# Kernel optimization log

Hardware: AMD Instinct MI355X
Metric: run time of the kernel (lower is better)

## Reference

```python
import jax, jax.numpy as jnp
from jax import lax

D_MODEL = 2048
BATCH = 4
SEQ = 4096
DEPTH = 4

GRID_W = 64
CTX_LEN = 256
N_MIXERS = 2
N_RET_LAYERS = (DEPTH + 1) // 2
N_MLA_LAYERS = DEPTH // 2

RET_HEADS = 8
RET_DK = D_MODEL // RET_HEADS
RET_DV = 2 * D_MODEL // RET_HEADS
RET_CHUNK = 128
RET_ROPE_BASE = 10000.0
GN_EPS = 1e-6

MLA_HEADS = 16
MLA_Q_LORA = 512
MLA_KV_LORA = 512
MLA_D_NOPE = 128
MLA_D_ROPE = 64
MLA_D_V = 128
MLA_Q_BLOCK = 128
MLA_SCALE = (MLA_D_NOPE + MLA_D_ROPE) ** -0.5
AXIAL_ROPE_BASE = 10000.0
RMS_EPS = 1e-6

FFN_HIDDEN = (((8 * D_MODEL + 2) // 3) + 255) // 256 * 256

DEEPNORM_ALPHA = (2 * DEPTH) ** 0.25
DEEPNORM_BETA = (8 * DEPTH) ** -0.25
LN_EPS = 1e-5


def layer_norm(x, g, b):
    xf = x.astype(jnp.float32)
    mu = jnp.mean(xf, axis=-1, keepdims=True)
    var = jnp.mean(jnp.square(xf - mu), axis=-1, keepdims=True)
    return ((xf - mu) * lax.rsqrt(var + LN_EPS) * g + b).astype(x.dtype)


def rms_norm(x, g):
    xf = x.astype(jnp.float32)
    return (xf * lax.rsqrt(jnp.mean(jnp.square(xf), axis=-1, keepdims=True) + RMS_EPS) * g).astype(x.dtype)


def rope_tables(pos, inv_freq):
    ang = pos.astype(jnp.float32)[:, None] * inv_freq[None, :]
    return jnp.cos(ang), jnp.sin(ang)


def apply_rope(x, cos, sin):
    x1, x2 = jnp.split(x, 2, axis=-1)
    c = cos[:, None, :]
    s = sin[:, None, :]
    return jnp.concatenate([x1 * c - x2 * s, x1 * s + x2 * c], axis=-1).astype(x.dtype)


def apply_rope_2d(x, row_cos, row_sin, col_cos, col_sin):
    xr, xc = jnp.split(x, 2, axis=-1)
    return jnp.concatenate([apply_rope(xr, row_cos, row_sin), apply_rope(xc, col_cos, col_sin)], axis=-1)


def modulation(cond, w, b):
    return jnp.split(jax.nn.silu(cond) @ w + b, 6, axis=-1)


def retention_chunkwise(q, k, v, log_gamma, s0):
    B, H, N, dk = q.shape
    dv = v.shape[-1]
    C = RET_CHUNK
    nc = N // C

    def to_chunks(t):
        return t.reshape(B, H, nc, C, t.shape[-1]).transpose(2, 0, 1, 3, 4)

    idx = jnp.arange(C, dtype=jnp.float32)
    diff = idx[:, None] - idx[None, :]
    intra = jnp.where(diff >= 0, jnp.exp(log_gamma[:, None, None] * jnp.maximum(diff, 0.0)), 0.0)
    q_dec = jnp.exp(log_gamma[:, None] * (idx + 1.0))[:, :, None]
    k_dec = jnp.exp(log_gamma[:, None] * (C - 1.0 - idx))[:, :, None]
    c_dec = jnp.exp(log_gamma * C)[:, None, None]

    def step(S, qkv):
        qc, kc, vc = qkv
        scores = jnp.einsum('bhid,bhjd->bhij', qc, kc) * intra
        o = jnp.einsum('bhij,bhjv->bhiv', scores, vc) + jnp.einsum('bhid,bhdv->bhiv', qc * q_dec, S)
        S = S * c_dec + jnp.einsum('bhjd,bhjv->bhdv', kc * k_dec, vc)
        return S, o

    S, o = lax.scan(step, s0, (to_chunks(q), to_chunks(k), to_chunks(v)))
    return o.transpose(1, 2, 0, 3, 4).reshape(B, H, N, dv), S


def head_group_norm(o):
    mu = jnp.mean(o, axis=-1, keepdims=True)
    var = jnp.mean(jnp.square(o - mu), axis=-1, keepdims=True)
    o = (o - mu) * lax.rsqrt(var + GN_EPS)
    B, H, N, dv = o.shape
    return o.transpose(0, 2, 1, 3).reshape(B, N, H * dv)


def retention_mixer(u_x, u_c, ret_cos, ret_sin, w_qkv, w_g, decay_logit, w_o, ctx_out):
    H, dk, dv = RET_HEADS, RET_DK, RET_DV

    def project(u):
        B, N, _ = u.shape
        q, k, v = jnp.split(u @ w_qkv, [H * dk, 2 * H * dk], axis=-1)
        return q.reshape(B, N, H, dk), k.reshape(B, N, H, dk) * (dk ** -0.5), v.reshape(B, N, H, dv)

    def heads_first(t):
        return t.astype(jnp.float32).transpose(0, 2, 1, 3)

    q_x, k_x, v_x = project(u_x)
    q_x = apply_rope(q_x, ret_cos, ret_sin)
    k_x = apply_rope(k_x, ret_cos, ret_sin)
    q_x, k_x, v_x = heads_first(q_x), heads_first(k_x), heads_first(v_x)
    q_c, k_c, v_c = project(u_c)
    q_c, k_c, v_c = heads_first(q_c), heads_first(k_c), heads_first(v_c)

    log_gamma = jax.nn.log_sigmoid(decay_logit.astype(jnp.float32))
    s0 = jnp.zeros((q_x.shape[0], H, dk, dv), jnp.float32)
    flip = lambda t: jnp.flip(t, axis=2)
    oc_f, sc_f = retention_chunkwise(q_c, k_c, v_c, log_gamma[0], s0)
    ox_f, _ = retention_chunkwise(q_x, k_x, v_x, log_gamma[0], sc_f)
    oc_b, sc_b = retention_chunkwise(flip(q_c), flip(k_c), flip(v_c), log_gamma[1], s0)
    ox_b, _ = retention_chunkwise(flip(q_x), flip(k_x), flip(v_x), log_gamma[1], sc_b)

    def combine(u, o_f, o_b):
        g_f, g_b = jnp.split(u @ w_g, 2, axis=-1)
        y = (jax.nn.silu(g_f) * head_group_norm(o_f).astype(u.dtype)
             + jax.nn.silu(g_b) * head_group_norm(o_b).astype(u.dtype))
        return y @ w_o

    y_x = combine(u_x, ox_f, flip(ox_b))
    y_c = combine(u_c, oc_f, flip(oc_b)) if ctx_out else None
    return y_x, y_c


def mla_attend(qn, qr, kn, kr, v):
    s = jnp.einsum('bqhd,bkhd->bhqk', qn, kn) + jnp.einsum('bqhd,bkd->bhqk', qr, kr)
    p = jax.nn.softmax(s.astype(jnp.float32) * MLA_SCALE, axis=-1)
    return jnp.einsum('bhqk,bkhd->bqhd', p.astype(v.dtype), v)


def mla_block_attention(qn, qr, kn, kr, v):
    B, N, H, _ = qn.shape
    nb = N // MLA_Q_BLOCK

    def blocks(t):
        return t.reshape(B, nb, MLA_Q_BLOCK, *t.shape[2:]).swapaxes(0, 1)

    o = lax.map(lambda qs: mla_attend(qs[0], qs[1], kn, kr, v), (blocks(qn), blocks(qr)))
    return o.swapaxes(0, 1).reshape(B, N, H, MLA_D_V)


def mla_mixer(u_x, u_c, row_cos, row_sin, col_cos, col_sin,
              w_dq, g_q, w_uq, w_dkv, g_kv, w_ukv, w_o, ctx_out):
    H, dn, dr, dv = MLA_HEADS, MLA_D_NOPE, MLA_D_ROPE, MLA_D_V

    def queries(u):
        B, N, _ = u.shape
        q = (rms_norm(u @ w_dq, g_q) @ w_uq).reshape(B, N, H, dn + dr)
        return q[..., :dn], q[..., dn:]

    def keys_values(u):
        B, N, _ = u.shape
        ckv = u @ w_dkv
        c_kv = rms_norm(ckv[..., :MLA_KV_LORA], g_kv)
        kr = ckv[..., MLA_KV_LORA:]
        kv = (c_kv @ w_ukv).reshape(B, N, H, dn + dv)
        return kv[..., :dn], kr, kv[..., dn:]

    qn_x, qr_x = queries(u_x)
    qr_x = apply_rope_2d(qr_x, row_cos, row_sin, col_cos, col_sin)
    kn_x, kr_x, v_x = keys_values(u_x)
    kr_x = apply_rope_2d(kr_x[:, :, None, :], row_cos, row_sin, col_cos, col_sin)[:, :, 0, :]
    kn_c, kr_c, v_c = keys_values(u_c)

    kn = jnp.concatenate([kn_x, kn_c], axis=1)
    kr = jnp.concatenate([kr_x, kr_c], axis=1)
    v = jnp.concatenate([v_x, v_c], axis=1)
    B, N, _ = u_x.shape
    o_x = mla_block_attention(qn_x, qr_x, kn, kr, v)
    y_x = o_x.reshape(B, N, H * dv) @ w_o
    y_c = None
    if ctx_out:
        qn_c, qr_c = queries(u_c)
        o_c = mla_attend(qn_c, qr_c, kn_c, kr_c, v_c)
        y_c = o_c.reshape(B, u_c.shape[1], H * dv) @ w_o
    return y_x, y_c


def swiglu(u, w_in, w_out):
    a, b = jnp.split(u @ w_in, 2, axis=-1)
    return (jax.nn.silu(a) * b) @ w_out


def setup_inputs(seed: int = 0) -> dict:
    key = jax.random.key(seed)
    ks = jax.random.split(key, 21)
    f32 = jnp.float32
    D, F = D_MODEL, FFN_HIDDEN

    def nrm(k, shape, scale):
        return jax.random.normal(k, shape, f32) * scale

    ret_qkv_w = 2 * RET_HEADS * RET_DK + RET_HEADS * RET_DV
    base_logit = jnp.log(2.0 ** (5.0 + jnp.arange(RET_HEADS, dtype=f32)) - 1.0)
    return {
        'x': nrm(ks[0], (BATCH, SEQ, D), 1.0),
        'c': nrm(ks[1], (BATCH, D), 1.0),
        'ctx': nrm(ks[2], (BATCH, CTX_LEN, D), 1.0),
        'c_ctx': nrm(ks[3], (D,), 1.0),
        'ada_w': nrm(ks[4], (DEPTH, D, 6 * D), 0.5 * D ** -0.5),
        'ada_b': nrm(ks[5], (DEPTH, 6 * D), 0.02),
        'ln_g': 1.0 + nrm(ks[6], (DEPTH, 2, D), 0.02),
        'ln_b': nrm(ks[7], (DEPTH, 2, D), 0.02),
        'ret_w_qkv': nrm(ks[8], (N_RET_LAYERS, D, ret_qkv_w), D ** -0.5),
        'ret_w_g': nrm(ks[9], (N_RET_LAYERS, D, 2 * RET_HEADS * RET_DV), D ** -0.5),
        'ret_decay_logit': base_logit + nrm(ks[10], (N_RET_LAYERS, 2, RET_HEADS), 0.1),
        'ret_w_o': nrm(ks[11], (N_RET_LAYERS, RET_HEADS * RET_DV, D), DEEPNORM_BETA * (RET_HEADS * RET_DV) ** -0.5),
        'mla_w_dq': nrm(ks[12], (N_MLA_LAYERS, D, MLA_Q_LORA), D ** -0.5),
        'mla_g_q': 1.0 + nrm(ks[13], (N_MLA_LAYERS, MLA_Q_LORA), 0.02),
        'mla_w_uq': nrm(ks[14], (N_MLA_LAYERS, MLA_Q_LORA, MLA_HEADS * (MLA_D_NOPE + MLA_D_ROPE)), MLA_Q_LORA ** -0.5),
        'mla_w_dkv': nrm(ks[15], (N_MLA_LAYERS, D, MLA_KV_LORA + MLA_D_ROPE), D ** -0.5),
        'mla_g_kv': 1.0 + nrm(ks[16], (N_MLA_LAYERS, MLA_KV_LORA), 0.02),
        'mla_w_ukv': nrm(ks[17], (N_MLA_LAYERS, MLA_KV_LORA, MLA_HEADS * (MLA_D_NOPE + MLA_D_V)), MLA_KV_LORA ** -0.5),
        'mla_w_o': nrm(ks[18], (N_MLA_LAYERS, MLA_HEADS * MLA_D_V, D), DEEPNORM_BETA * (MLA_HEADS * MLA_D_V) ** -0.5),
        'ffn_w_in': nrm(ks[19], (DEPTH, D, 2 * F), D ** -0.5),
        'ffn_w_out': nrm(ks[20], (DEPTH, F, D), DEEPNORM_BETA * F ** -0.5),
    }


def reference(x, c, ctx, c_ctx, ada_w, ada_b, ln_g, ln_b,
              ret_w_qkv, ret_w_g, ret_decay_logit, ret_w_o,
              mla_w_dq, mla_g_q, mla_w_uq, mla_w_dkv, mla_g_kv, mla_w_ukv, mla_w_o,
              ffn_w_in, ffn_w_out):
    N = x.shape[1]
    ROWS = N // GRID_W
    rows = jnp.repeat(jnp.arange(ROWS), GRID_W)
    cols = jnp.tile(jnp.arange(GRID_W), ROWS)
    t = jnp.arange(N)

    axial_dim = MLA_D_ROPE // 2
    axial_inv = AXIAL_ROPE_BASE ** (-jnp.arange(axial_dim // 2, dtype=jnp.float32) * 2.0 / axial_dim)
    row_cos, row_sin = rope_tables(rows, axial_inv)
    col_cos, col_sin = rope_tables(cols, axial_inv)
    ret_inv = RET_ROPE_BASE ** (-jnp.linspace(0.0, 1.0, RET_DK // 2, dtype=jnp.float32))
    ret_cos, ret_sin = rope_tables(t, ret_inv)

    h_x, h_c = x, ctx
    for i in range(DEPTH):
        ctx_out = i < DEPTH - 1
        sh_a, sc_a, g_a, sh_f, sc_f, g_f = [m[:, None, :] for m in modulation(c, ada_w[i], ada_b[i])]
        csh_a, csc_a, cg_a, csh_f, csc_f, cg_f = modulation(c_ctx, ada_w[i], ada_b[i])

        u_x = h_x * (1.0 + sc_a) + sh_a
        u_c = h_c * (1.0 + csc_a) + csh_a
        j = i // N_MIXERS
        if i % N_MIXERS == 0:
            y_x, y_c = retention_mixer(u_x, u_c, ret_cos, ret_sin, ret_w_qkv[j], ret_w_g[j],
                                       ret_decay_logit[j], ret_w_o[j], ctx_out)
# ... rest of the reference not shown
```

## Files before the change

kernel.hip:

```cpp
#include <hip/hip_runtime.h>
#include <cstdio>
#include <cstdint>
#define MK_LAUNCH_PER_PHASE 0
namespace pg8 {
#define PG8_LAS __attribute__((address_space(3)))
typedef unsigned short bf16_t;
typedef short bf16x8 __attribute__((ext_vector_type(8)));
typedef float f32x4 __attribute__((ext_vector_type(4)));
typedef unsigned u32x4 __attribute__((ext_vector_type(4)));
constexpr int BM = 256, BK = 64, HALF = 128, HTB = HALF * BK * 2  , STAGE_BYTES = 8 * HTB, NXCD = 8, WGM = 8;

__host__ __device__ __forceinline__ int lds_byte(int r, int c) { const int st = (r >> 4) * 2 + (c >> 5), rr = r & 15, cc = c & 31, ob = rr * 64 + cc * 2; return st * 1024 + (ob ^ (((ob >> 9) & 1) << 5)); }
__host__ __device__ __forceinline__ void stage_rc(int b, int& R, int& C) { const int st = b / 1024, sb = b % 1024, swz = sb ^ (((sb >> 9) & 1) << 5); R = (st >> 1) * 16 + swz / 64; C = (st & 1) * 32 + (swz % 64) / 2; }
__host__ __device__ __forceinline__ int perm32(int rho) { const int n = rho >> 4, i = rho & 15; return 8 * (i >> 2) + 4 * n + (i & 3); }

struct Unit { int pm, pn, k0, nt, ks; };
struct Gemm { const bf16_t* A; const bf16_t* Bt; int M, N, K; };

struct StaticOrder {
    int nM, nN, nwg, G, c;
    __host__ __device__ void init(int M, int N, int G_, int c_) { nM = M / BM; nN = N / BM; nwg = nM * nN; G = G_; c = c_; }
    __host__ __device__ bool next(int i, Unit& u) const {
        const long L = (long)i * G + c; if (L >= nwg) return false;
        int wgid = (int)L; { const int q = nwg / NXCD, r = nwg % NXCD, xcd = wgid % NXCD, off = wgid / NXCD; wgid = (xcd < r ? xcd * (q + 1) : r * (q + 1) + (xcd - r) * q) + off; }
// ... 434 lines not shown
};
__device__ __forceinline__ float rms_rstd(const float* p) { const f32x4 a = *(const f32x4*)p, b = *(const f32x4*)(p + 4); return rsqrtf(((a[0] + a[1]) + (a[2] + a[3]) + (b[0] + b[1]) + (b[2] + b[3])) * (1.0f / 512.0f) + RMS_EPS); }
struct EpiUKV {
    static constexpr bool PERM = true, AFTER_DRAIN = false;
    bf16 *KN, *VB; const float* ssq;
    __device__ __forceinline__ void operator()(AccRef acc, const pg8::Unit& u, int wr, int wc, int fr, int fq) const {
        const int row0 = u.pm * 256 + wr * 64 + fr, cw = u.pn * 128 + wc * 32 + 8 * fq;
#pragma unroll
        for (int ai = 0; ai < 2; ++ai)
#pragma unroll
            for (int m = 0; m < 4; ++m) { const int r = row0 + ai * 128 + m * 16; const float rs = rms_rstd(ssq + (size_t)r * 16 + 8);
#pragma unroll
                for (int bj = 0; bj < 2; ++bj) { const f32x4 v0 = acc[ai][bj][m][0] * rs, v1 = acc[ai][bj][m][1] * rs;
                    v4u w; w.x = cvt_pk_bf16(v0[0], v0[1]); w.y = cvt_pk_bf16(v0[2], v0[3]); w.z = cvt_pk_bf16(v1[0], v1[1]); w.w = cvt_pk_bf16(v1[2], v1[3]);
                    *(v4u*)((bj ? VB : KN) + (size_t)r * 2048 + cw) = w; } }
    }
};
struct EpiUQ {
    static constexpr bool PERM = true, AFTER_DRAIN = false;
    bf16* QB; const float* acs; const float* ssq;
    __device__ __forceinline__ void operator()(AccRef acc, const pg8::Unit& u, int wr, int wc, int fr, int fq) const {
        const int row0 = u.pm * 256 + wr * 64 + fr, tj = u.pm % 17; const bool isctx = (tj == 16); const int t0 = tj * 256 + wr * 64 + fr;
#pragma unroll
        for (int bj = 0; bj < 2; ++bj) { const int blk = 4 * u.pn + 2 * bj + (wc >> 1); const bool rope = ((blk % 3) == 2) && !isctx;
            const int col = u.pn * 256 + bj * 128 + wc * 32 + 8 * fq, p0 = 16 * (wc & 1) + 4 * fq;
#pragma unroll
            for (int ai = 0; ai < 2; ++ai)
#pragma unroll
                for (int m = 0; m < 4; ++m) { const int r = row0 + ai * 128 + m * 16, t = t0 + ai * 128 + m * 16; const float rs = rms_rstd(ssq + (size_t)r * 16);
                    f32x4 v0 = acc[ai][bj][m][0] * rs, v1 = acc[ai][bj][m][1] * rs;
                    if (rope) { const f32x4* cp = (const f32x4*)(acs + ((size_t)t * 32 + p0) * 2); const f32x4 c0 = cp[0], c1 = cp[1];
                        v0 = (f32x4){v0[0] * c0[0] - v0[1] * c0[1], v0[0] * c0[1] + v0[1] * c0[0], v0[2] * c0[2] - v0[3] * c0[3], v0[2] * c0[3] + v0[3] * c0[2]};
                        v1 = (f32x4){v1[0] * c1[0] - v1[1] * c1[1], v1[0] * c1[1] + v1[1] * c1[0], v1[2] * c1[2] - v1[3] * c1[3], v1[2] * c1[3] + v1[3] * c1[2]}; }
                    v4u w; w.x = cvt_pk_bf16(v0[0], v0[1]); w.y = cvt_pk_bf16(v0[2], v0[3]); w.z = cvt_pk_bf16(v1[0], v1[1]); w.w = cvt_pk_bf16(v1[2], v1[3]);
                    *(v4u*)(QB + (size_t)r * 3072 + col) = w; } }
    }
};

__device__ __forceinline__ int srccol(int mode, int n, int halfn) {
    if (mode == 1) { if (n >= 4096) return n; const int d = n & 255; return (n & ~255) + ((d & 1) ? 128 + (d >> 1) : (d >> 1)); }
    if (mode == 2) { const int t = n >> 8, r = n & 255; return (r < 128) ? t * 128 + r : halfn + t * 128 + (r - 128); }
    if (mode == 4) { const int h = n / 192, d = n - h * 192; if (d < 128) return n; const int p = d - 128, hf = p >> 5, dd = p & 31; return h * 192 + 128 + hf * 32 + ((dd & 1) ? 16 + (dd >> 1) : (dd >> 1)); }
    if (mode == 5) { const int hf = n >> 5, dd = n & 31; return 512 + hf * 32 + ((dd & 1) ? 16 + (dd >> 1) : (dd >> 1)); }
    return n;
}
struct CvtJob { const float* W; bf16* WT; int ldw, K, Nd, mode, halfn; const float* kscale; };
template <bool KS> __device__ __forceinline__ void transpose_item(const CvtJob& J, LAS float* scr, int item, int lane) {
    const int nblk = J.Nd / 32, kb = item / nblk, nb = item - kb * nblk, k0 = 64 * kb, n0 = 32 * nb;
    const int sc = srccol(J.mode, n0 + (lane & 31), J.halfn);
#pragma unroll
    for (int i = 0; i < 32; ++i) { const int kk = 2 * i + (lane >> 5); float w = J.W[(size_t)(k0 + kk) * J.ldw + sc]; if (KS) w *= J.kscale[k0 + kk]; scr[kk * 33 + (lane & 31)] = w; }
    LDS_WAIT(); asm volatile("" ::: "memory");
    const int c = lane & 7;
#pragma unroll
    for (int j = 0; j < 4; ++j) { const int n = (lane >> 3) + 8 * j; const LAS float* s = scr + (8 * c) * 33 + n;
        v4u o; o.x = cvt_pk_bf16(s[0 * 33], s[1 * 33]); o.y = cvt_pk_bf16(s[2 * 33], s[3 * 33]); o.z = cvt_pk_bf16(s[4 * 33], s[5 * 33]); o.w = cvt_pk_bf16(s[6 * 33], s[7 * 33]);
        *(v4u*)(J.WT + (size_t)(n0 + n) * J.K + k0 + 8 * c) = o; }
    LDS_WAIT(); asm volatile("" ::: "memory");
}

struct Args { const float* in[21]; float* out; unsigned char* ws; int ph_lo, ph_hi; };
enum { I_X = 0, I_C, I_CTX, I_CCTX, I_ADAW, I_ADAB, I_LNG, I_LNB, I_RWQKV, I_RWG, I_RDEC, I_RWO, I_MWDQ, I_MGQ, I_MWUQ, I_MWDKV, I_MGKV, I_MWUKV, I_MWO, I_FWIN, I_FWOUT };

__device__ __forceinline__ CvtJob cvt_job(const Args& a, int j) {
    unsigned char* ws = a.ws; CvtJob J; J.mode = 0; J.halfn = 0; J.kscale = nullptr;
    if (j < 6) { const int l = j / 3, k = j - 3 * l;
        if (k == 0) { J.W = a.in[I_RWQKV] + (size_t)l * 2048 * 8192; J.WT = (bf16*)(ws + WS_WQKV) + (size_t)l * 8192 * 2048; J.ldw = 8192; J.K = 2048; J.Nd = 8192; J.mode = 1; }
        else if (k == 1) { J.W = a.in[I_RWG] + (size_t)l * 2048 * 8192; J.WT = (bf16*)(ws + WS_WG) + (size_t)l * 8192 * 2048; J.ldw = 8192; J.K = 2048; J.Nd = 8192; J.mode = 2; J.halfn = 4096; }
        else { J.W = a.in[I_RWO] + (size_t)l * 4096 * 2048; J.WT = (bf16*)(ws + WS_WOR) + (size_t)l * 2048 * 4096; J.ldw = 2048; J.K = 4096; J.Nd = 2048; }
    } else if (j < 18) { const int jj = j - 6, l = jj / 6, k = jj - 6 * l; bf16* wd = (bf16*)(ws + WS_WD) + (size_t)l * 1280 * 2048;
        if (k == 0) { J.W = a.in[I_MWDQ] + (size_t)l * 2048 * 512; J.WT = wd; J.ldw = 512; J.K = 2048; J.Nd = 512; }
        else if (k == 1) { J.W = a.in[I_MWDKV] + (size_t)l * 2048 * 576; J.WT = wd + (size_t)512 * 2048; J.ldw = 576; J.K = 2048; J.Nd = 512; }
        else if (k == 2) { J.W = a.in[I_MWDKV] + (size_t)l * 2048 * 576; J.WT = wd + (size_t)1024 * 2048; J.ldw = 576; J.K = 2048; J.Nd = 64; J.mode = 5; }
        else if (k == 3) { J.W = a.in[I_MWUQ] + (size_t)l * 512 * 3072; J.WT = (bf16*)(ws + WS_WUQ) + (size_t)l * 3072 * 512; J.ldw = 3072; J.K = 512; J.Nd = 3072; J.mode = 4; J.kscale = a.in[I_MGQ] + (size_t)l * 512; }
        else if (k == 4) { J.W = a.in[I_MWUKV] + (size_t)l * 512 * 4096; J.WT = (bf16*)(ws + WS_WUKV) + (size_t)l * 4096 * 512; J.ldw = 4096; J.K = 512; J.Nd = 4096; J.kscale = a.in[I_MGKV] + (size_t)l * 512; }
        else { J.W = a.in[I_MWO] + (size_t)l * 2048 * 2048; J.WT = (bf16*)(ws + WS_WOM) + (size_t)l * 2048 * 2048; J.ldw = 2048; J.K = 2048; J.Nd = 2048; }
    } else { const int jj = j - 18, l = jj >> 1;
        if ((jj & 1) == 0) { J.W = a.in[I_FWIN] + (size_t)l * 2048 * 11264; J.WT = (bf16*)(ws + WS_WIN) + (size_t)l * 11264 * 2048; J.ldw = 11264; J.K = 2048; J.Nd = 11264; J.mode = 2; J.halfn = 5632; }
        else { J.W = a.in[I_FWOUT] + (size_t)l * 5632 * 2048; J.WT = (bf16*)(ws + WS_WOUT) + (size_t)l * 2048 * 5632; J.ldw = 2048; J.K = 5632; J.Nd = 2048; }
    }
    return J;
}
constexpr int N_CVT_JOBS = 26;
__host__ __device__ constexpr bool cvt_deferred(int j) { return !(j < 3 || j == 18 || j == 19); }
__host__ __device__ constexpr int def_job(int k) { return k < 6 ? 6 + k : k < 8 ? 20 + (k - 6) : k < 11 ? 3 + (k - 8) : k < 13 ? 22 + (k - 11) : k < 19 ? 12 + (k - 13) : 24 + (k - 19); }
constexpr int N_DEF_JOBS = 21, DEF_MLA = 512 + 512 + 64 + 768 + 1024 + 2048, DEF_FFN = 11264 + 5632, DEF_RET = 2 * 8192 + 4096;
constexpr int DEF_DL0 = DEF_MLA + DEF_FFN, DEF_DL1 = DEF_DL0 + DEF_RET + DEF_FFN, DEF_DL2 = DEF_DL1 + DEF_MLA + DEF_FFN;
constexpr int N_DEF_ITEMS = DEF_DL2;

__device__ __forceinline__ bool def_resolve(const Args& a, int idx, int lim, CvtJob& J, int& it) {
    if (idx >= lim) return false;
    int cum = 0;
    for (int k = 0; k < N_DEF_JOBS; ++k) { const CvtJob Jj = cvt_job(a, def_job(k)); const int nit = (Jj.K / 64) * (Jj.Nd / 32);
        if (idx < cum + nit) { J = Jj; it = idx - cum; return true; }
        cum += nit; }
    return false;
}
__device__ __forceinline__ void convert_deferred(const Args& a, LAS float* scr, int lane, int first, int stride, int cnt, int lim = N_DEF_ITEMS) {
    for (int k0 = 0; k0 < cnt; k0 += 4) {
        int q0 = 0;
        while (q0 < 4) {
            CvtJob J; int it0; const int idx0 = first + (k0 + q0) * stride;
            if (!def_resolve(a, idx0, lim, J, it0)) return;
            const int nblk = J.Nd / 32, nit = (J.K / 64) * nblk;
            int m = 1; while (q0 + m < 4 && it0 + m * stride < nit && idx0 + m * stride < lim) ++m;
            float r[4][32];
#pragma unroll
            for (int x = 0; x < 4; ++x) if (x < m) { const int it = it0 + x * stride, kb = it / nblk, nb = it - kb * nblk, kk0 = 64 * kb, n0 = 32 * nb; const int sc = srccol(J.mode, n0 + (lane & 31), J.halfn);
                const float* wp = J.W + (size_t)(kk0 + (lane >> 5)) * J.ldw + sc;
#pragma unroll
                for (int i = 0; i < 32; ++i) r[x][i] = wp[(size_t)(2 * i) * J.ldw]; }
#pragma unroll
            for (int x = 0; x < 4; ++x) if (x < m) { const int it = it0 + x * stride, kb = it / nblk, nb = it - kb * nblk, kk0 = 64 * kb, n0 = 32 * nb;
#pragma unroll
                for (int i = 0; i < 32; ++i) { const int kk = 2 * i + (lane >> 5); float w = r[x][i]; if (J.kscale) w *= J.kscale[kk0 + kk]; scr[kk * 33 + (lane & 31)] = w; }
                LDS_WAIT(); asm volatile("" ::: "memory");
                const int c = lane & 7;
#pragma unroll
                for (int j = 0; j < 4; ++j) { const int n = (lane >> 3) + 8 * j; const LAS float* s = scr + (8 * c) * 33 + n;
                    v4u o; o.x = cvt_pk_bf16(s[0 * 33], s[1 * 33]); o.y = cvt_pk_bf16(s[2 * 33], s[3 * 33]); o.z = cvt_pk_bf16(s[4 * 33], s[5 * 33]); o.w = cvt_pk_bf16(s[6 * 33], s[7 * 33]);
                    *(v4u*)(J.WT + (size_t)(n0 + n) * J.K + kk0 + 8 * c) = o; }
                LDS_WAIT(); asm volatile("" ::: "memory"); }
            q0 += m;
        }
    }
}
__device__ __forceinline__ void phase_pro_a(const Args& a, LAS unsigned char* lds, int tid, int lane, int wave, int vcu, int G) {
    unsigned char* ws = a.ws;
    const int gw = vcu * NWAVES + wave, NGW = G * NWAVES;
#ifndef PROA_REP_CVT
#define PROA_REP_CVT 1
#endif
#ifndef PROA_REP_GEMV
#define PROA_REP_GEMV 1
#endif
    for (int rep_c = 0; rep_c < PROA_REP_CVT; ++rep_c)
    { LAS float* scr = (LAS float*)(lds + wave * 16384);
      int cum = 0;
      for (int j = 0; j < N_CVT_JOBS; ++j) { if (cvt_deferred(j)) continue; const CvtJob J = cvt_job(a, j); const int nit = (J.K / 64) * (J.Nd / 32);
          int start = (gw - cum) % NGW; if (start < 0) start += NGW;
          if (J.kscale) { for (int it = start; it < nit; it += NGW) transpose_item<true>(J, scr, it, lane); }
          else { for (int it = start; it < nit; it += NGW) transpose_item<false>(J, scr, it, lane); }
          cum = (cum + nit) % NGW; }
      const int gt = vcu * 512 + tid, NT = G * 512;
      for (int l = 0; l < 2; ++l) { v4u* z = (v4u*)((bf16*)(ws + WS_WD) + (size_t)l * 1280 * 2048 + (size_t)1088 * 2048);
          for (int i = gt; i < 192 * 2048 / 8; i += NT) z[i] = (v4u){0u, 0u, 0u, 0u}; }
    }
    __syncthreads();
    { const int gt = vcu * 512 + tid, NT = G * 512; f32x2* rcs = (f32x2*)(ws + WS_RCS); f32x2* acs = (f32x2*)(ws + WS_ACS);
      for (int e = gt; e < 4096 * 128; e += NT) { const int t = e >> 7, j = e & 127; const float inv = exp2f(-((float)j * (1.0f / 127.0f)) * 13.287712379549449f);
          const float ang = (float)t * inv; rcs[e] = (f32x2){cosf(ang), sinf(ang)}; }
      for (int e = gt; e < 4096 * 32; e += NT) { const int t = e >> 5, p = e & 31; const int j = p & 15; const float inv = exp2f(-((float)j * (1.0f / 16.0f)) * 13.287712379549449f);
          const float pos = (p < 16) ? (float)(t >> 6) : (float)(t & 63); const float ang = pos * inv; acs[e] = (f32x2){cosf(ang), sinf(ang)}; }
    }
    { LAS float* sc = (LAS float*)lds;
      LAS float* red = (LAS float*)(lds + 5 * 2048 * 4);
      for (int i = tid; i < 5 * 2048; i += 512) { const float v = (i < 4 * 2048) ? a.in[I_C][i] : a.in[I_CCTX][i - 4 * 2048]; sc[i] = silu_f(v); }
      __syncthreads();
      float* mod = (float*)(ws + WS_MOD);
      const int kq = lane >> 4, c4 = lane & 15;
      for (int rep_g = 0; rep_g < PROA_REP_GEMV; ++rep_g)
      for (int it = vcu; it < 4 * 192; it += G) { const int layer = it / 192, col0 = (it - layer * 192) * 64;
          const float* Wl = a.in[I_ADAW] + (size_t)layer * 2048 * 12288 + col0 + 4 * c4;
          float acc[5][4];
#pragma unroll
          for (int r = 0; r < 5; ++r)
#pragma unroll
              for (int e = 0; e < 4; ++e) acc[r][e] = 0.f;
#pragma unroll 8
          for (int j = 0; j < 64; ++j) { const int k = wave * 256 + 4 * j + kq; const f32x4 w = *(const f32x4*)(Wl + (size_t)k * 12288);
#pragma unroll
              for (int r = 0; r < 5; ++r) { const float s = sc[r * 2048 + k]; acc[r][0] += s * w[0]; acc[r][1] += s * w[1]; acc[r][2] += s * w[2]; acc[r][3] += s * w[3]; } }
#pragma unroll
          for (int r = 0; r < 5; ++r)
#pragma unroll
              for (int e = 0; e < 4; ++e) { float v = acc[r][e]; v += shx(v, 16, lane); v += shx(v, 32, lane); acc[r][e] = v; }
// ... 411 lines not shown
  SLOAD(0); VM_WAIT(); SWRITE(0); __syncthreads();
  qkt(pA0, pA1, K_lds, R_lds, qr, r32, hi); partialSM(pA0, pA1, m_reg, mnA, alA);
  SLOAD(KVBLK);
  VM_WAIT(); SWRITE(1); __syncthreads();
  for (int j = 1; j + 1 < NT; j += 2) {
    SBAR(); qkt(pB0, pB1, K_lds + SHM_K, R_lds + SHM_R, qr, r32, hi);
    finishSM(pA0, pA1, alA, l_reg, pa0, pa1, pa2, pa3); SBAR();
    SLOAD((j + 1) * KVBLK); SBAR();
    pv_d0(o, vb0, pa0, pa1, pa2, pa3); partialSM(pB0, pB1, m_reg, mnB, alB);
    __syncthreads(); VM_WAIT(); SWRITE(0);
    RESC(alB); __syncthreads();
    SBAR(); qkt(pA0, pA1, K_lds, R_lds, qr, r32, hi);
    finishSM(pB0, pB1, alB, l_reg, pa0, pa1, pa2, pa3); SBAR();
    SLOAD((j + 2) * KVBLK); SBAR();
    pv_d0(o, vb0 + SHM_V, pa0, pa1, pa2, pa3); partialSM(pA0, pA1, m_reg, mnA, alA);
    __syncthreads(); VM_WAIT(); SWRITE(1);
    RESC(alA); __syncthreads();
  }
  SBAR(); qkt(pB0, pB1, K_lds + SHM_K, R_lds + SHM_R, qr, r32, hi);
  finishSM(pA0, pA1, alA, l_reg, pa0, pa1, pa2, pa3); SBAR();
  pv_d0(o, vb0, pa0, pa1, pa2, pa3); partialSM(pB0, pB1, m_reg, mnB, alB);
  __syncthreads(); RESC(alB);
  finishSM(pB0, pB1, alB, l_reg, pa0, pa1, pa2, pa3); SBAR();
  pv_d0(o, vb0 + SHM_V, pa0, pa1, pa2, pa3);
  if (hi == 0) li_l[r32] = l_reg; asm volatile("s_waitcnt lgkmcnt(0)" ::: "memory");
  float rli[16];
#pragma unroll
  for (int r = 0; r < 16; ++r) rli[r] = __builtin_amdgcn_rcpf(li_l[crow(r, hi)]);
  bf16* Ow = Ob + (size_t)(wid * QBLK) * LDO;
#pragma unroll
  for (int r = 0; r < 16; ++r) { const int orow = crow(r, hi);
#pragma unroll
    for (int d0 = 0; d0 < 4; ++d0) Ow[(size_t)orow * LDO + d0 * 32 + r32] = (bf16)(cvt_pk_bf16(o[d0][r] * rli[r], 0.f) & 0xffffu); }
  __syncthreads();
#undef SLOAD
#undef SWRITE
#undef RESC
}
}

__device__ __forceinline__ void phase_attn(const Args& a, bool withctx, LAS unsigned char* lds, int tid, int vcu, int G) {
    const bf16* QB = (const bf16*)(a.ws + WS_QB); const bf16* KN = (const bf16*)(a.ws + WS_KN); const bf16* KR = (const bf16*)(a.ws + WS_KR); const bf16* VB = (const bf16*)(a.ws + WS_VB);
    bf16* AO = (bf16*)(a.ws + WS_AO);
    const int nunits = 1024 + (withctx ? 64 : 0);
    for (int u = vcu; u < nunits; u += G) {
        int b, h, qrow0, krow0, seq;
        if (u < 1024) { const int bh = u >> 4, qb = u & 15; b = bh >> 4; h = bh & 15; qrow0 = b * TPB + qb * 256; krow0 = b * TPB; seq = TPB; }
        else { const int v = u - 1024; b = v >> 4; h = v & 15; qrow0 = b * TPB + SEQ; krow0 = b * TPB + SEQ; seq = CTXL; }
        att::attn_body(QB + (size_t)qrow0 * 3072 + h * 192, KN + (size_t)krow0 * 2048 + h * 128, KR + (size_t)krow0 * 64, VB + (size_t)krow0 * 2048 + h * 128,
                       AO + (size_t)qrow0 * 2048 + h * 128, seq, lds, tid);
    }
}

constexpr int PH_PER_LAYER = 10, PH_TOTAL = 2 + DEPTH * PH_PER_LAYER;
#ifndef MK_LAUNCH_PER_PHASE
#define MK_LAUNCH_PER_PHASE 0
#endif

__global__ void __launch_bounds__(NWAVES * 64, 2) fwd(Args a) {
    extern __shared__ __attribute__((aligned(16))) unsigned char lds_raw[];
    LAS unsigned char* lds = (LAS unsigned char*)lds_raw;
    const int tid = threadIdx.x, lane = tid & 63, wave = __builtin_amdgcn_readfirstlane(tid >> 6);
    const int G = gridDim.x; const int bx = blockIdx.x; const int vcu = (G % 8 == 0) ? (bx % 8) * (G / 8) + bx / 8 : bx;
    volatile LAS unsigned* MISC = (volatile LAS unsigned*)(lds + MISC_OFF);
    for (int u = tid; u < (LDS_BYTES - LDSCTL_OFF) / 4; u += NWAVES * 64) ((LAS unsigned*)(lds + LDSCTL_OFF))[u] = 0u;
    __syncthreads();
    const int lo = a.ph_lo, hi = a.ph_hi; const bool use_bar = (hi - lo) > 1;
    XcdBarrier bar; bar.bar = (unsigned*)(a.ws + WS_CTL) + CW_BAR; bar.x = 0; bar.st = MISC + 8;
    if (use_bar) bar = xcd_barrier_post((unsigned*)(a.ws + WS_CTL) + CW_BAR, MISC + 8);
#ifndef DBLMASK
#define DBLMASK 0u
#endif
#define REP(k) (((DBLMASK >> (k)) & 1) ? 2 : 1)
#ifndef PHMASK
#define PHMASK 0xFFFFFFFFu
#endif
#define IN(k) (lo <= (k) && (k) < hi)
#define SEAM(k) do { if ((k) + 1 < hi) xcd_barrier(bar, wave); } while (0)
#define U ((const bf16*)(ws + WS_U))
#define Y ((bf16*)(ws + WS_Y))
#define FRESH_TID() int lane_l; asm volatile("v_mbcnt_lo_u32_b32 %0, -1, 0\n\tv_mbcnt_hi_u32_b32 %0, -1, %0" : "=v"(lane_l));     const int wave_l = wave, tid_l = (wave << 6) | lane_l; (void)tid_l; (void)wave_l; size_t wz_ = 0; asm volatile("" : "+s"(wz_)); Args al = a; al.ws = a.ws + wz_; unsigned char* ws = al.ws; (void)ws;     int bxl = bx, vcul = vcu; asm volatile("" : "+s"(bxl), "+s"(vcul)); (void)bxl; (void)vcul

#define TAIL(cur_, fi_, cnt_) do { if (G == 256 && bxl >= (fi_)) convert_deferred(al, (LAS float*)(lds + wave_l * 16384), lane_l, (cur_) + (bxl - (fi_)) * NWAVES + wave_l, (G - (fi_)) * NWAVES, (cnt_)); } while (0)
    constexpr int TC_A = 8, TC_WIN = 12, TC_WOUT = 8, TC_DQKV = 12;
    constexpr int SZ_A = 128 * 8 * TC_A, SZ_WIN = 80 * 8 * TC_WIN, SZ_WOUT = 128 * 8 * TC_WOUT, SZ_DQKV = 172 * 8 * TC_DQKV;
    constexpr int TS_QKV0 = 0, TS_GATE0 = TS_QKV0 + SZ_A, TS_WIN0 = TS_GATE0 + SZ_A, TS_WOUT0 = TS_WIN0 + SZ_WIN, TS_DQKV = TS_WOUT0 + SZ_WOUT, TS_WIN1 = TS_DQKV + SZ_DQKV, TS_WOUT1 = TS_WIN1 + SZ_WIN,
                  TS_QKV2 = TS_WOUT1 + SZ_WOUT, TS_GATE2 = TS_QKV2 + SZ_A, TS_WIN2 = TS_GATE2 + SZ_A, TS_WOUT2 = TS_WIN2 + SZ_WIN, TS_END = TS_WOUT2 + SZ_WOUT;
    static_assert(TS_DQKV >= DEF_DL0 && TS_QKV2 >= DEF_DL1 && TS_END >= DEF_DL2, "the tail slots of layers 0 / 0-1 / 0-2 must cover what layers 1 / 2 / 3 need");

    if (((PHMASK >> 0) & 1) && IN(0)) { for (int rep = 0; rep < REP(0); ++rep) { FRESH_TID(); phase_pro_a(al, lds, tid_l, lane_l, wave_l, vcul, G); __syncthreads(); } SEAM(0); }
    if (((PHMASK >> 1) & 1) && IN(1)) { FRESH_TID(); phase_pro_b(al, lane_l, wave_l, vcul, G); SEAM(1); }

    for (int layer = 0; layer < DEPTH; ++layer) {
        const int pb = 2 + layer * PH_PER_LAYER; const int j = layer >> 1; const bool last = (layer == DEPTH - 1);
        if ((layer & 1) == 0) {
            if (((PHMASK >> 2) & 1) && IN(pb + 0)) { FRESH_TID();
                pg8::Gemm g{U, (const bf16*)(ws + WS_WQKV) + (size_t)j * 8192 * 2048, M, 8192, 2048}; pg8::TileOrder S; S.init(NTM, 32, G, bxl, 0, 0, 32);
                EpiQKV E{(bf16*)(ws + WS_RQ), (bf16*)(ws + WS_RK), (bf16*)(ws + WS_RV), (const float*)(ws + WS_RCS)};
                for (int rep = 0; rep < REP(2); ++rep) { pg8::gemm_phase<EpiQKV, pg8::TileOrder, true, true>(lds, g, S, E, tid_l); __syncthreads(); } if (layer == 0) TAIL(TS_QKV0, 128, TC_A); else TAIL(TS_QKV2, 128, TC_A); SEAM(pb + 0); }
            if (((PHMASK >> 3) & 1) && IN(pb + 1)) { for (int rep = 0; rep < REP(3); ++rep) { FRESH_TID(); phase_ret_scan(al, j, lds, tid_l, lane_l, wave_l, vcul, G); __syncthreads(); } SEAM(pb + 1); }
            if (((PHMASK >> 4) & 1) && IN(pb + 2)) { FRESH_TID();
                pg8::Gemm g{U, (const bf16*)(ws + WS_WG) + (size_t)j * 8192 * 2048, M, 8192, 2048}; pg8::TileOrder S; S.init(NTM, 32, G, bxl, 0, 0, 32);
                EpiGate E{(const bf16*)(ws + WS_OF), (const bf16*)(ws + WS_OB), (const float*)(ws + WS_PART), (bf16*)(ws + WS_YG)};
                for (int rep = 0; rep < REP(4); ++rep) { pg8::gemm_phase<EpiGate, pg8::TileOrder, true, true>(lds, g, S, E, tid_l); __syncthreads(); } if (layer == 0) TAIL(TS_GATE0, 128, TC_A); else TAIL(TS_GATE2, 128, TC_A); SEAM(pb + 2); }
            if (((PHMASK >> 5) & 1) && IN(pb + 3)) { FRESH_TID();
                pg8::Gemm g{(const bf16*)(ws + WS_YG), (const bf16*)(ws + WS_WOR) + (size_t)j * 2048 * 4096, M, 2048, 4096}; pg8::TileOrder S; S.init(NTL, 8, G, bxl, 1, KSPLIT, 64);
                EpiBf E{Y, Y, 2048, 0, (float*)(ws + WS_YP)};
                for (int rep = 0; rep < REP(5); ++rep) { pg8::gemm_phase<EpiBf, pg8::TileOrder, true, true>(lds, g, S, E, tid_l); __syncthreads(); } SEAM(pb + 3); }
        } else {
            if (((PHMASK >> 6) & 1) && IN(pb + 0)) { FRESH_TID();
                pg8::Gemm g{U, (const bf16*)(ws + WS_WD) + (size_t)j * 1280 * 2048, M, 1280, 2048}; pg8::TileOrder S; S.init(NTM, 5, G, bxl, 0, 0, 32);
                EpiDQKV E{(bf16*)(ws + WS_CQN), (bf16*)(ws + WS_CKVN), (bf16*)(ws + WS_KR), (float*)(ws + WS_SSQ), (const float*)(ws + WS_ACS)};
                for (int rep = 0; rep < REP(6); ++rep) { pg8::gemm_phase<EpiDQKV, pg8::TileOrder, true, true>(lds, g, S, E, tid_l); __syncthreads(); } if (layer == 1) TAIL(TS_DQKV, 84, TC_DQKV); SEAM(pb + 0); }
            if (((PHMASK >> 8) & 1) && IN(pb + 2)) { FRESH_TID();
                { pg8::Gemm g{(const bf16*)(ws + WS_CQN), (const bf16*)(ws + WS_WUQ) + (size_t)j * 3072 * 512, M, 3072, 512}; pg8::TileOrder S; S.init(last ? NTL : NTM, 12, G, bxl, last ? 1 : 0, 0, 8);
                  EpiUQ E{(bf16*)(ws + WS_QB), (const float*)(ws + WS_ACS), (const float*)(ws + WS_SSQ)};
                  for (int rep = 0; rep < REP(8); ++rep) { pg8::gemm_phase<EpiUQ, pg8::TileOrder, true, true>(lds, g, S, E, tid_l); __syncthreads(); } }
                __syncthreads();
                { pg8::Gemm g{(const bf16*)(ws + WS_CKVN), (const bf16*)(ws + WS_WUKV) + (size_t)j * 4096 * 512, M, 4096, 512}; pg8::TileOrder S; S.init(NTM, 16, G, bxl, 0, 0, 8);
                  EpiUKV E{(bf16*)(ws + WS_KN), (bf16*)(ws + WS_VB), (const float*)(ws + WS_SSQ)};
                  for (int rep = 0; rep < REP(8); ++rep) { pg8::gemm_phase<EpiUKV, pg8::TileOrder, true, true>(lds, g, S, E, tid_l); __syncthreads(); } }
                SEAM(pb + 2); }
            if (((PHMASK >> 9) & 1) && IN(pb + 3)) { FRESH_TID(); for (int rep = 0; rep < REP(9); ++rep) phase_attn(al, !last, lds, tid_l, vcul, G); SEAM(pb + 3); }
            if (((PHMASK >> 10) & 1) && IN(pb + 4)) { FRESH_TID();
                pg8::Gemm g{(const bf16*)(ws + WS_AO), (const bf16*)(ws + WS_WOM) + (size_t)j * 2048 * 2048, M, 2048, 2048}; pg8::TileOrder S; S.init(NTL, 8, G, bxl, 1, last ? 0 : KSPLIT, 32);
                EpiBf E{Y, Y, 2048, 0, (float*)(ws + WS_YP)};
                for (int rep = 0; rep < REP(10); ++rep) { pg8::gemm_phase<EpiBf, pg8::TileOrder, true, true>(lds, g, S, E, tid_l); __syncthreads(); } SEAM(pb + 4); }
        }
        if (((PHMASK >> 11) & 1) && IN(pb + 5)) { if (REP(11) > 1) { FRESH_TID(); phase_ln(al, layer, 0, lds, tid_l, lane_l, wave_l, vcul, G, true); } FRESH_TID(); phase_ln(al, layer, 0, lds, tid_l, lane_l, wave_l, vcul, G); SEAM(pb + 5); }
        if (((PHMASK >> 12) & 1) && IN(pb + 6)) { FRESH_TID();
            pg8::Gemm g{U, (const bf16*)(ws + WS_WIN) + (size_t)layer * 11264 * 2048, M, 11264, 2048}; pg8::TileOrder S; S.init(last ? NTL : NTM, 44, G, bxl, last ? 1 : 0, 0, 32);
            EpiSwiglu E{(bf16*)(ws + WS_HID)};
#if defined(SPLIT_WIN_PROBE)
            { pg8::TileOrder S1 = S; S1.ilim = 6; pg8::gemm_phase<EpiSwiglu, pg8::TileOrder, true, true>(lds, g, S1, E, tid_l); __syncthreads(); xcd_barrier(bar, wave);
              pg8::TileOrder S2 = S; S2.ioff = 6; pg8::gemm_phase<EpiSwiglu, pg8::TileOrder, true, true>(lds, g, S2, E, tid_l); __syncthreads(); } SEAM(pb + 6); }
#else
            for (int rep = 0; rep < REP(12); ++rep) { pg8::gemm_phase<EpiSwiglu, pg8::TileOrder, true, true>(lds, g, S, E, tid_l); __syncthreads(); } if (layer < 3) TAIL(layer == 0 ? TS_WIN0 : layer == 1 ? TS_WIN1 : TS_WIN2, 176, TC_WIN); SEAM(pb + 6); }
#endif
        if (((PHMASK >> 13) & 1) && IN(pb + 7)) { FRESH_TID();
            pg8::Gemm g{(const bf16*)(ws + WS_HID), (const bf16*)(ws + WS_WOUT) + (size_t)layer * 2048 * 5632, M, 2048, 5632}; pg8::TileOrder S; S.init(NTL, 8, G, bxl, 1, last ? 0 : KSPLIT, 88);
            EpiBf E{Y, Y, 2048, 0, (float*)(ws + WS_YP)};
            for (int rep = 0; rep < REP(13); ++rep) { pg8::gemm_phase<EpiBf, pg8::TileOrder, true, true>(lds, g, S, E, tid_l); __syncthreads(); } if (layer < 3) TAIL(layer == 0 ? TS_WOUT0 : layer == 1 ? TS_WOUT1 : TS_WOUT2, 128, TC_WOUT); SEAM(pb + 7); }
        if (((PHMASK >> 14) & 1) && IN(pb + 8) && layer < 3 && G != 256) { FRESH_TID();
            const int c0 = layer == 0 ? 0 : layer == 1 ? DEF_DL0 : DEF_DL1, c1 = layer == 0 ? DEF_DL0 : layer == 1 ? DEF_DL1 : DEF_DL2; const int NGW = G * NWAVES;
            convert_deferred(al, (LAS float*)(lds + wave_l * 16384), lane_l, c0 + vcul * NWAVES + wave_l, NGW, ((c1 - c0 + NGW - 1) / NGW + 3) & ~3, c1); __syncthreads(); }
        if (((PHMASK >> 14) & 1) && IN(pb + 8)) { if (REP(11) > 1) { FRESH_TID(); phase_ln(al, layer, 1, lds, tid_l, lane_l, wave_l, vcul, G, true); } FRESH_TID(); phase_ln(al, layer, 1, lds, tid_l, lane_l, wave_l, vcul, G); SEAM(pb + 8); }
    }
#undef IN
#undef SEAM
#undef U
#undef Y
}

extern "C" void kernel_launch(void* const* d_in, const int* in_sizes, int n_in, void* d_out, int out_size, void* d_ws, size_t ws_size, hipStream_t stream) {
    static int grid = 0;
    if (grid == 0) {
        if (n_in != 21 || ws_size < WS_END) { fprintf(stderr, "kernel_launch: need 21 inputs and %zu bytes of workspace; got %d, %zu\n", (size_t)WS_END, n_in, ws_size); grid = -1; return; }
        int dev = 0, cus = 0, per_cu = 0;
        if (hipGetDevice(&dev) != hipSuccess || hipDeviceGetAttribute(&cus, hipDeviceAttributeMultiprocessorCount, dev) != hipSuccess) { grid = -1; return; }
        if (hipFuncSetAttribute((const void*)fwd, hipFuncAttributeMaxDynamicSharedMemorySize, LDS_BYTES) != hipSuccess) { fprintf(stderr, "kernel_launch: hipFuncSetAttribute failed\n"); grid = -1; return; }
        if (hipOccupancyMaxActiveBlocksPerMultiprocessor(&per_cu, (const void*)fwd, NWAVES * 64, LDS_BYTES) != hipSuccess || per_cu < 1)
            fprintf(stderr, "kernel_launch: occupancy query reports %d workgroups per CU\n", per_cu);
        (void)hipGetLastError();
        grid = cus;
    }
    if (grid < 0) return;
    if (hipMemsetAsync((char*)d_ws + WS_CTL, 0, CTL_ZERO_BYTES, stream) != hipSuccess) return;
    Args a{};
    for (int i = 0; i < 21; ++i) a.in[i] = (const float*)d_in[i];
    a.out = (float*)d_out; a.ws = (unsigned char*)d_ws;
#if MK_LAUNCH_PER_PHASE
    for (int p = 0; p < PH_TOTAL; ++p) {
        const int pl = (p - 2) % PH_PER_LAYER, layer = (p - 2) / PH_PER_LAYER;
        if (p >= 2 && (pl == 9 || (pl == 4 && (layer & 1) == 0))) continue;
        a.ph_lo = p; a.ph_hi = p + 1;
        hipLaunchKernelGGL(fwd, dim3(grid), dim3(NWAVES * 64), LDS_BYTES, stream, a);
    }
#else
    a.ph_lo = 0; a.ph_hi = PH_TOTAL;
    hipLaunchKernelGGL(fwd, dim3(grid), dim3(NWAVES * 64), LDS_BYTES, stream, a);
#endif
    const hipError_t le = hipPeekAtLastError();
    if (le != hipSuccess) fprintf(stderr, "kernel_launch: launch failed: %s\n", hipGetErrorName(le));
}
```

Measured before the change: 10.32 ms.

## Restructure deferred weight conversion to prologue plus layer-0/1 tails

Changes which weight-conversion jobs are deferred: the MLA weights used by layer 1 and the layer-1 FFN weights are no longer deferred, so they are presumably converted in the prologue. The remaining deferred jobs (layer-2 retention, layer-3 MLA, layer-2/3 FFN) are drained only in tail slots of layers 0–1 and in one bulk pass at the end of layer 1. Per-layer deadline ordering and the layer-2 tail slots are removed. This simplifies scheduling and finishes conversion earlier, at the cost of a heavier prologue and a bigger bulk conversion step during layer 1.

```diff
diff --git a/kernel.hip b/kernel.hip
--- a/kernel.hip
+++ b/kernel.hip
@@ -540,16 +540,13 @@
     return J;
 }
 constexpr int N_CVT_JOBS = 26;
-__host__ __device__ constexpr bool cvt_deferred(int j) { return !(j < 3 || j == 18 || j == 19); }
-__host__ __device__ constexpr int def_job(int k) { return k < 6 ? 6 + k : k < 8 ? 20 + (k - 6) : k < 11 ? 3 + (k - 8) : k < 13 ? 22 + (k - 11) : k < 19 ? 12 + (k - 13) : 24 + (k - 19); }
-constexpr int N_DEF_JOBS = 21, DEF_MLA = 512 + 512 + 64 + 768 + 1024 + 2048, DEF_FFN = 11264 + 5632, DEF_RET = 2 * 8192 + 4096;
-constexpr int DEF_DL0 = DEF_MLA + DEF_FFN, DEF_DL1 = DEF_DL0 + DEF_RET + DEF_FFN, DEF_DL2 = DEF_DL1 + DEF_MLA + DEF_FFN;
-constexpr int N_DEF_ITEMS = DEF_DL2;
+__host__ __device__ constexpr bool cvt_deferred(int j) { return (j >= 3 && j < 6) || (j >= 12 && j < 18) || (j >= 22); }
+constexpr int N_DEF_ITEMS = 2 * 8192 + 4096 + (512 + 512 + 64 + 768 + 1024 + 2048) + 2 * (11264 + 5632);
 
 __device__ __forceinline__ bool def_resolve(const Args& a, int idx, int lim, CvtJob& J, int& it) {
     if (idx >= lim) return false;
     int cum = 0;
-    for (int k = 0; k < N_DEF_JOBS; ++k) { const CvtJob Jj = cvt_job(a, def_job(k)); const int nit = (Jj.K / 64) * (Jj.Nd / 32);
+    for (int j = 0; j < N_CVT_JOBS; ++j) { if (!cvt_deferred(j)) continue; const CvtJob Jj = cvt_job(a, j); const int nit = (Jj.K / 64) * (Jj.Nd / 32);
         if (idx < cum + nit) { J = Jj; it = idx - cum; return true; }
         cum += nit; }
     return false;
@@ -1127,11 +1124,7 @@
 #define FRESH_TID() int lane_l; asm volatile("v_mbcnt_lo_u32_b32 %0, -1, 0\n\tv_mbcnt_hi_u32_b32 %0, -1, %0" : "=v"(lane_l));     const int wave_l = wave, tid_l = (wave << 6) | lane_l; (void)tid_l; (void)wave_l; size_t wz_ = 0; asm volatile("" : "+s"(wz_)); Args al = a; al.ws = a.ws + wz_; unsigned char* ws = al.ws; (void)ws;     int bxl = bx, vcul = vcu; asm volatile("" : "+s"(bxl), "+s"(vcul)); (void)bxl; (void)vcul
 
 #define TAIL(cur_, fi_, cnt_) do { if (G == 256 && bxl >= (fi_)) convert_deferred(al, (LAS float*)(lds + wave_l * 16384), lane_l, (cur_) + (bxl - (fi_)) * NWAVES + wave_l, (G - (fi_)) * NWAVES, (cnt_)); } while (0)
-    constexpr int TC_A = 8, TC_WIN = 12, TC_WOUT = 8, TC_DQKV = 12;
-    constexpr int SZ_A = 128 * 8 * TC_A, SZ_WIN = 80 * 8 * TC_WIN, SZ_WOUT = 128 * 8 * TC_WOUT, SZ_DQKV = 172 * 8 * TC_DQKV;
-    constexpr int TS_QKV0 = 0, TS_GATE0 = TS_QKV0 + SZ_A, TS_WIN0 = TS_GATE0 + SZ_A, TS_WOUT0 = TS_WIN0 + SZ_WIN, TS_DQKV = TS_WOUT0 + SZ_WOUT, TS_WIN1 = TS_DQKV + SZ_DQKV, TS_WOUT1 = TS_WIN1 + SZ_WIN,
-                  TS_QKV2 = TS_WOUT1 + SZ_WOUT, TS_GATE2 = TS_QKV2 + SZ_A, TS_WIN2 = TS_GATE2 + SZ_A, TS_WOUT2 = TS_WIN2 + SZ_WIN, TS_END = TS_WOUT2 + SZ_WOUT;
-    static_assert(TS_DQKV >= DEF_DL0 && TS_QKV2 >= DEF_DL1 && TS_END >= DEF_DL2, "the tail slots of layers 0 / 0-1 / 0-2 must cover what layers 1 / 2 / 3 need");
+    constexpr int TS_QKV = 0, TS_GATE = TS_QKV + 128 * 8 * 8, TS_WIN0 = TS_GATE + 128 * 8 * 8, TS_WOUT0 = TS_WIN0 + 80 * 8 * 12, TS_DQKV = TS_WOUT0 + 128 * 8 * 8, TS_WIN1 = TS_DQKV + 172 * 8 * 12, TS_WOUT1 = TS_WIN1 + 80 * 8 * 12, TS_END = TS_WOUT1 + 128 * 8 * 8;
 
     if (((PHMASK >> 0) & 1) && IN(0)) { for (int rep = 0; rep < REP(0); ++rep) { FRESH_TID(); phase_pro_a(al, lds, tid_l, lane_l, wave_l, vcul, G); __syncthreads(); } SEAM(0); }
     if (((PHMASK >> 1) & 1) && IN(1)) { FRESH_TID(); phase_pro_b(al, lane_l, wave_l, vcul, G); SEAM(1); }
@@ -1142,12 +1135,12 @@
             if (((PHMASK >> 2) & 1) && IN(pb + 0)) { FRESH_TID();
                 pg8::Gemm g{U, (const bf16*)(ws + WS_WQKV) + (size_t)j * 8192 * 2048, M, 8192, 2048}; pg8::TileOrder S; S.init(NTM, 32, G, bxl, 0, 0, 32);
                 EpiQKV E{(bf16*)(ws + WS_RQ), (bf16*)(ws + WS_RK), (bf16*)(ws + WS_RV), (const float*)(ws + WS_RCS)};
-                for (int rep = 0; rep < REP(2); ++rep) { pg8::gemm_phase<EpiQKV, pg8::TileOrder, true, true>(lds, g, S, E, tid_l); __syncthreads(); } if (layer == 0) TAIL(TS_QKV0, 128, TC_A); else TAIL(TS_QKV2, 128, TC_A); SEAM(pb + 0); }
+                for (int rep = 0; rep < REP(2); ++rep) { pg8::gemm_phase<EpiQKV, pg8::TileOrder, true, true>(lds, g, S, E, tid_l); __syncthreads(); } if (layer == 0) TAIL(TS_QKV, 128, 8); SEAM(pb + 0); }
             if (((PHMASK >> 3) & 1) && IN(pb + 1)) { for (int rep = 0; rep < REP(3); ++rep) { FRESH_TID(); phase_ret_scan(al, j, lds, tid_l, lane_l, wave_l, vcul, G); __syncthreads(); } SEAM(pb + 1); }
             if (((PHMASK >> 4) & 1) && IN(pb + 2)) { FRESH_TID();
                 pg8::Gemm g{U, (const bf16*)(ws + WS_WG) + (size_t)j * 8192 * 2048, M, 8192, 2048}; pg8::TileOrder S; S.init(NTM, 32, G, bxl, 0, 0, 32);
                 EpiGate E{(const bf16*)(ws + WS_OF), (const bf16*)(ws + WS_OB), (const float*)(ws + WS_PART), (bf16*)(ws + WS_YG)};
-                for (int rep = 0; rep < REP(4); ++rep) { pg8::gemm_phase<EpiGate, pg8::TileOrder, true, true>(lds, g, S, E, tid_l); __syncthreads(); } if (layer == 0) TAIL(TS_GATE0, 128, TC_A); else TAIL(TS_GATE2, 128, TC_A); SEAM(pb + 2); }
+                for (int rep = 0; rep < REP(4); ++rep) { pg8::gemm_phase<EpiGate, pg8::TileOrder, true, true>(lds, g, S, E, tid_l); __syncthreads(); } if (layer == 0) TAIL(TS_GATE, 128, 8); SEAM(pb + 2); }
             if (((PHMASK >> 5) & 1) && IN(pb + 3)) { FRESH_TID();
                 pg8::Gemm g{(const bf16*)(ws + WS_YG), (const bf16*)(ws + WS_WOR) + (size_t)j * 2048 * 4096, M, 2048, 4096}; pg8::TileOrder S; S.init(NTL, 8, G, bxl, 1, KSPLIT, 64);
                 EpiBf E{Y, Y, 2048, 0, (float*)(ws + WS_YP)};
@@ -1156,7 +1149,7 @@
             if (((PHMASK >> 6) & 1) && IN(pb + 0)) { FRESH_TID();
                 pg8::Gemm g{U, (const bf16*)(ws + WS_WD) + (size_t)j * 1280 * 2048, M, 1280, 2048}; pg8::TileOrder S; S.init(NTM, 5, G, bxl, 0, 0, 32);
                 EpiDQKV E{(bf16*)(ws + WS_CQN), (bf16*)(ws + WS_CKVN), (bf16*)(ws + WS_KR), (float*)(ws + WS_SSQ), (const float*)(ws + WS_ACS)};
-                for (int rep = 0; rep < REP(6); ++rep) { pg8::gemm_phase<EpiDQKV, pg8::TileOrder, true, true>(lds, g, S, E, tid_l); __syncthreads(); } if (layer == 1) TAIL(TS_DQKV, 84, TC_DQKV); SEAM(pb + 0); }
+                for (int rep = 0; rep < REP(6); ++rep) { pg8::gemm_phase<EpiDQKV, pg8::TileOrder, true, true>(lds, g, S, E, tid_l); __syncthreads(); } if (layer == 1) TAIL(TS_DQKV, 84, 12); SEAM(pb + 0); }
             if (((PHMASK >> 8) & 1) && IN(pb + 2)) { FRESH_TID();
                 { pg8::Gemm g{(const bf16*)(ws + WS_CQN), (const bf16*)(ws + WS_WUQ) + (size_t)j * 3072 * 512, M, 3072, 512}; pg8::TileOrder S; S.init(last ? NTL : NTM, 12, G, bxl, last ? 1 : 0, 0, 8);
                   EpiUQ E{(bf16*)(ws + WS_QB), (const float*)(ws + WS_ACS), (const float*)(ws + WS_SSQ)};
@@ -1180,15 +1173,14 @@
             { pg8::TileOrder S1 = S; S1.ilim = 6; pg8::gemm_phase<EpiSwiglu, pg8::TileOrder, true, true>(lds, g, S1, E, tid_l); __syncthreads(); xcd_barrier(bar, wave);
               pg8::TileOrder S2 = S; S2.ioff = 6; pg8::gemm_phase<EpiSwiglu, pg8::TileOrder, true, true>(lds, g, S2, E, tid_l); __syncthreads(); } SEAM(pb + 6); }
 #else
-            for (int rep = 0; rep < REP(12); ++rep) { pg8::gemm_phase<EpiSwiglu, pg8::TileOrder, true, true>(lds, g, S, E, tid_l); __syncthreads(); } if (layer < 3) TAIL(layer == 0 ? TS_WIN0 : layer == 1 ? TS_WIN1 : TS_WIN2, 176, TC_WIN); SEAM(pb + 6); }
+            for (int rep = 0; rep < REP(12); ++rep) { pg8::gemm_phase<EpiSwiglu, pg8::TileOrder, true, true>(lds, g, S, E, tid_l); __syncthreads(); } if (layer < 2) TAIL(layer == 0 ? TS_WIN0 : TS_WIN1, 176, 12); SEAM(pb + 6); }
 #endif
         if (((PHMASK >> 13) & 1) && IN(pb + 7)) { FRESH_TID();
             pg8::Gemm g{(const bf16*)(ws + WS_HID), (const bf16*)(ws + WS_WOUT) + (size_t)layer * 2048 * 5632, M, 2048, 5632}; pg8::TileOrder S; S.init(NTL, 8, G, bxl, 1, last ? 0 : KSPLIT, 88);
             EpiBf E{Y, Y, 2048, 0, (float*)(ws + WS_YP)};
-            for (int rep = 0; rep < REP(13); ++rep) { pg8::gemm_phase<EpiBf, pg8::TileOrder, true, true>(lds, g, S, E, tid_l); __syncthreads(); } if (layer < 3) TAIL(layer == 0 ? TS_WOUT0 : layer == 1 ? TS_WOUT1 : TS_WOUT2, 128, TC_WOUT); SEAM(pb + 7); }
-        if (((PHMASK >> 14) & 1) && IN(pb + 8) && layer < 3 && G != 256) { FRESH_TID();
-            const int c0 = layer == 0 ? 0 : layer == 1 ? DEF_DL0 : DEF_DL1, c1 = layer == 0 ? DEF_DL0 : layer == 1 ? DEF_DL1 : DEF_DL2; const int NGW = G * NWAVES;
-            convert_deferred(al, (LAS float*)(lds + wave_l * 16384), lane_l, c0 + vcul * NWAVES + wave_l, NGW, ((c1 - c0 + NGW - 1) / NGW + 3) & ~3, c1); __syncthreads(); }
+            for (int rep = 0; rep < REP(13); ++rep) { pg8::gemm_phase<EpiBf, pg8::TileOrder, true, true>(lds, g, S, E, tid_l); __syncthreads(); } if (layer < 2) TAIL(layer == 0 ? TS_WOUT0 : TS_WOUT1, 128, 8); SEAM(pb + 7); }
+        if (((PHMASK >> 14) & 1) && IN(pb + 8) && layer == 1) { FRESH_TID();
+            const int c0 = (G == 256) ? TS_END : 0; if (c0 < N_DEF_ITEMS) { const int NGW = G * NWAVES; convert_deferred(al, (LAS float*)(lds + wave_l * 16384), lane_l, c0 + vcul * NWAVES + wave_l, NGW, ((N_DEF_ITEMS - c0 + NGW - 1) / NGW + 3) & ~3); } __syncthreads(); }
         if (((PHMASK >> 14) & 1) && IN(pb + 8)) { if (REP(11) > 1) { FRESH_TID(); phase_ln(al, layer, 1, lds, tid_l, lane_l, wave_l, vcul, G, true); } FRESH_TID(); phase_ln(al, layer, 1, lds, tid_l, lane_l, wave_l, vcul, G); SEAM(pb + 8); }
     }
 #undef IN
```

Result: no change. 10.30 ms, median of 2 (-0.2%).
